# Kernel tuning notes

Measured on AMD Instinct MI355X. Metric: run time of the kernel, lower is better.

The kernel has to match this reference:

```python
import jax, jax.numpy as jnp
from jax import lax
import numpy as np

D_MODEL = 1024
BATCH = 16
SEQ = 2048
DEPTH = 2

GRID_W = 64
CTX_LEN = 256
HEAD_DIM = 64
ATT_WIDTH = D_MODEL // 2
ML_WIDTH = D_MODEL // 4
POOL_WIDTH = D_MODEL - ATT_WIDTH - ML_WIDTH
MIX_WIDTH = ATT_WIDTH + ML_WIDTH + POOL_WIDTH
ATT_HEADS = ATT_WIDTH // HEAD_DIM
ATT_KV_HEADS = ATT_HEADS // 4
KV_WIDTH = ATT_KV_HEADS * HEAD_DIM
ML_HEADS = ML_WIDTH // HEAD_DIM
POOL_WINDOWS = (2, 4, 8, 16)
POOL_GROUPS = len(POOL_WINDOWS)
POOL_GROUP_DIM = POOL_WIDTH // POOL_GROUPS
N_GATES = 4 * ML_HEADS
IN_SPLITS = (ATT_WIDTH, KV_WIDTH, KV_WIDTH, ML_WIDTH, ML_WIDTH, ML_WIDTH, ML_WIDTH, N_GATES, POOL_WIDTH)
IN_WIDTH = sum(IN_SPLITS)
IN_OFFSETS = tuple(int(o) for o in np.cumsum(IN_SPLITS)[:-1])
D_FF = -(-8 * D_MODEL // (3 * 256)) * 256
Q_BLOCK = 128
CHUNK = 128
ROPE_THETA = 10000.0
EPS = 1e-6


F32 = jnp.float32


def rms_norm(x, g):
    xf = x.astype(F32)
    y = xf * lax.rsqrt(jnp.mean(xf * xf, -1, keepdims=True) + EPS)
    return (y * g.astype(F32)).astype(x.dtype)


def axial_rope_tables(rows):
    half = HEAD_DIM // 2
    inv_freq = 1.0 / (ROPE_THETA ** (jnp.arange(0, half, 2, dtype=F32) / half))
    row = jnp.repeat(jnp.arange(rows, dtype=F32), GRID_W)
    col = jnp.tile(jnp.arange(GRID_W, dtype=F32), rows)
    a_row = row[:, None] * inv_freq
    a_col = col[:, None] * inv_freq
    ang = jnp.concatenate([a_row, a_row, a_col, a_col], -1)
    return jnp.cos(ang), jnp.sin(ang)


def apply_rope(x, cos, sin):
    q = HEAD_DIM // 4
    xr = x.reshape(x.shape[:-1] + (2, 2, q))
    rot = jnp.stack([-xr[..., 1, :], xr[..., 0, :]], -2).reshape(x.shape)
    out = x.astype(F32) * cos[:, None, :] + rot.astype(F32) * sin[:, None, :]
    return out.astype(x.dtype)


def block_attention(q, k, v):
    B, T, Hq, d = q.shape
    Hk = k.shape[2]
    G = Hq // Hk
    nb = T // Q_BLOCK
    qb = q.reshape(B, nb, Q_BLOCK, Hk, G, d).swapaxes(0, 1)
    scale = d ** -0.5

    def one_block(qi):
        s = jnp.einsum('bqhgd,bkhd->bhgqk', qi, k, preferred_element_type=F32) * scale
        p = jax.nn.softmax(s, -1).astype(v.dtype)
        return jnp.einsum('bhgqk,bkhd->bqhgd', p, v)

    o = lax.map(one_block, qb)
    return o.swapaxes(0, 1).reshape(B, T, Hq * d)


def mlstm_scan(q, k, v, log_i, log_f, state):
    B, H, T, d = q.shape
    nc = T // CHUNK

    def split(a):
        a = a.astype(F32)
        return jnp.moveaxis(a.reshape(a.shape[:2] + (nc, CHUNK) + a.shape[3:]), 2, 0)

    xs = (split(q), split(k * d ** -0.5), split(v), split(log_i), split(log_f))
    tril = jnp.tril(jnp.ones((CHUNK, CHUNK), bool))

    def step(carry, inp):
        C, n, m = carry
        qc, kc, vc, li, lf = inp
        b = jnp.cumsum(lf, -1)
        dmat = jnp.where(tril, b[..., :, None] - b[..., None, :] + li[..., None, :], -jnp.inf)
        inter = b + m[..., None]
        m_t = jnp.maximum(inter, jnp.max(dmat, -1))
        w_inter = jnp.exp(inter - m_t)
        s = jnp.einsum('bhtd,bhsd->bhts', qc, kc) * jnp.exp(dmat - m_t[..., None])
        num = w_inter[..., None] * jnp.einsum('bhvk,bhtk->bhtv', C, qc) + jnp.einsum('bhts,bhsv->bhtv', s, vc)
        den = w_inter * jnp.einsum('bhk,bhtk->bht', n, qc) + jnp.sum(s, -1)
        h = num / jnp.maximum(jnp.abs(den), jnp.exp(-m_t))[..., None]
        b_last = b[..., -1]
        g = b_last[..., None] - b + li
        m_new = jnp.maximum(b_last + m, jnp.max(g, -1))
        a = jnp.exp(b_last + m - m_new)
        wk = jnp.exp(g - m_new[..., None])
        C_new = a[..., None, None] * C + jnp.einsum('bhs,bhsv,bhsk->bhvk', wk, vc, kc)
        n_new = a[..., None] * n + jnp.einsum('bhs,bhsk->bhk', wk, kc)
        return (C_new, n_new, m_new), h

    state, hs = lax.scan(step, state, xs)
    return jnp.moveaxis(hs, 0, 2).reshape(B, H, T, d), state


def bidir_mlstm(q_c, k_c, v_c, g_c, q_l, k_l, v_l, g_l):
    B, H, _, d = q_l.shape
    zero = (jnp.zeros((B, H, d, d), F32), jnp.zeros((B, H, d), F32), jnp.zeros((B, H), F32))
    outs_c, outs_l = [], []
    for direc in range(2):
        rev = (lambda a: jnp.flip(a, 2)) if direc else (lambda a: a)
        li_c, lf_c = g_c[2 * direc], jax.nn.log_sigmoid(g_c[2 * direc + 1])
        li_l, lf_l = g_l[2 * direc], jax.nn.log_sigmoid(g_l[2 * direc + 1])
        h_c, st = mlstm_scan(rev(q_c), rev(k_c), rev(v_c), rev(li_c), rev(lf_c), zero)
        h_l, _ = mlstm_scan(rev(q_l), rev(k_l), rev(v_l), rev(li_l), rev(lf_l), st)
        outs_c.append(rev(h_c))
        outs_l.append(rev(h_l))
    return outs_c[0] + outs_c[1], outs_l[0] + outs_l[1]


def mlstm_readout(h, o_pre, ml_norm):
    B, H, T, d = h.shape
    hn = rms_norm(h.transpose(0, 2, 1, 3), ml_norm.reshape(H, d)).reshape(B, T, H * d)
    return (hn * jax.nn.sigmoid(o_pre.astype(F32))).astype(o_pre.dtype)


def pool_mix(u, pool_w, pool_scale):
    B, T, _ = u.shape
    uf = u.astype(F32)
    cs = jnp.concatenate([jnp.zeros((B, 1, POOL_WIDTH), F32), jnp.cumsum(uf, 1)], 1)
    t = jnp.arange(T)
    outs = []
    for gi, w in enumerate(POOL_WINDOWS):
        lo = jnp.maximum(t - w // 2, 0)
        hi = jnp.minimum(t + w // 2, T)
        sl = slice(gi * POOL_GROUP_DIM, (gi + 1) * POOL_GROUP_DIM)
        csg = cs[:, :, sl]
        mean = (csg[:, hi] - csg[:, lo]) / (hi - lo).astype(F32)[None, :, None]
        outs.append(mean - uf[:, :, sl])
    p = jnp.stack(outs, 2)
    y = jnp.einsum('btgi,gio->btgo', p, pool_w.astype(F32)).reshape(B, T, POOL_WIDTH)
    return (y * pool_scale.astype(F32)).astype(u.dtype)


def swiglu(h, w_g, w_u, w_d):
    return (jax.nn.silu(h @ w_g) * (h @ w_u)) @ w_d


def hybrid_layer(xl, xc, c, c_ctx, w_ada, b_ada, norm_mix, w_in, b_gates, q_norm, k_norm, ml_norm,
                 pool_w, pool_scale, w_out, norm_ffn, w_ffn_gate, w_ffn_up, w_ffn_down, cos, sin, with_ctx_out):
    B, T, _ = xl.shape
    Tc = xc.shape[1]
    mod_l = (jax.nn.silu(c) @ w_ada + b_ada)[:, None, :]
    mod_c = jax.nn.silu(c_ctx) @ w_ada + b_ada
    sh1_l, sc1_l, g1_l, sh2_l, sc2_l, g2_l = jnp.split(mod_l, 6, -1)
    sh1_c, sc1_c, g1_c, sh2_c, sc2_c, g2_c = jnp.split(mod_c, 6, -1)

    hl = rms_norm(xl, norm_mix) * (1.0 + sc1_l) + sh1_l
    hc = rms_norm(xc, norm_mix) * (1.0 + sc1_c) + sh1_c
    aq_l, ak_l, av_l, mq_l, mk_l, mv_l, mo_l, mg_l, pp_l = jnp.split(hl @ w_in, IN_OFFSETS, -1)
    aq_c, ak_c, av_c, mq_c, mk_c, mv_c, mo_c, mg_c, pp_c = jnp.split(hc @ w_in, IN_OFFSETS, -1)

    q_l = apply_rope(rms_norm(aq_l.reshape(B, T, ATT_HEADS, HEAD_DIM), q_norm), cos, sin)
    k_l = apply_rope(rms_norm(ak_l.reshape(B, T, ATT_KV_HEADS, HEAD_DIM), k_norm), cos, sin)
    v_l = av_l.reshape(B, T, ATT_KV_HEADS, HEAD_DIM)
    k_c = rms_norm(ak_c.reshape(B, Tc, ATT_KV_HEADS, HEAD_DIM), k_norm)
    v_c = av_c.reshape(B, Tc, ATT_KV_HEADS, HEAD_DIM)
    att_l = block_attention(q_l, jnp.concatenate([k_l, k_c], 1), jnp.concatenate([v_l, v_c], 1))

    def ml_heads(a, n):
        return a.reshape(B, n, ML_HEADS, HEAD_DIM).transpose(0, 2, 1, 3)

    def ml_gates(gp, n):
        return (gp + b_gates).astype(F32).reshape(B, n, 4, ML_HEADS).transpose(2, 0, 3, 1)

    hm_c, hm_l = bidir_mlstm(ml_heads(mq_c, Tc), ml_heads(mk_c, Tc), ml_heads(mv_c, Tc), ml_gates(mg_c, Tc),
                             ml_heads(mq_l, T), ml_heads(mk_l, T), ml_heads(mv_l, T), ml_gates(mg_l, T))
    ml_l = mlstm_readout(hm_l, mo_l, ml_norm)

    pool_l = pool_mix(pp_l, pool_w, pool_scale)

    xl = xl + g1_l * (jnp.concatenate([att_l, ml_l, pool_l], -1) @ w_out)
    h2l = rms_norm(xl, norm_ffn) * (1.0 + sc2_l) + sh2_l
    xl = xl + g2_l * swiglu(h2l, w_ffn_gate, w_ffn_up, w_ffn_down)

    if with_ctx_out:
        q_c = rms_norm(aq_c.reshape(B, Tc, ATT_HEADS, HEAD_DIM), q_norm)
        att_c = block_attention(q_c, k_c, v_c)
        ml_c = mlstm_readout(hm_c, mo_c, ml_norm)
        pool_c = pool_mix(pp_c, pool_w, pool_scale)
        xc = xc + g1_c * (jnp.concatenate([att_c, ml_c, pool_c], -1) @ w_out)
        h2c = rms_norm(xc, norm_ffn) * (1.0 + sc2_c) + sh2_c
        xc = xc + g2_c * swiglu(h2c, w_ffn_gate, w_ffn_up, w_ffn_down)
    return xl, xc


def setup_inputs(seed: int = 0) -> dict:
    key = jax.random.key(seed)
    ks = jax.random.split(key, 22)

    def dense(k, shape, fan_in, mult=1.0):
        return mult * jax.random.normal(k, shape, F32) * fan_in ** -0.5

    def gain(k, shape):
        return 1.0 + 0.05 * jax.random.normal(k, shape, F32)

    f_bias = jnp.linspace(3.0, 6.0, ML_HEADS, dtype=F32)
    gate_base = jnp.stack([jnp.zeros_like(f_bias), f_bias, jnp.zeros_like(f_bias), f_bias])
    b_gates = (gate_base[None] + 0.1 * jax.random.normal(ks[8], (DEPTH, 4, ML_HEADS), F32)).reshape(DEPTH, N_GATES)
    return {
        'x': jax.random.normal(ks[0], (BATCH, SEQ, D_MODEL), F32),
        'c': jax.random.normal(ks[1], (BATCH, D_MODEL), F32),
        'ctx': jax.random.normal(ks[2], (BATCH, CTX_LEN, D_MODEL), F32),
        'c_ctx': jax.random.normal(ks[3], (D_MODEL,), F32),
        'w_ada': dense(ks[4], (DEPTH, D_MODEL, 6 * D_MODEL), D_MODEL, 0.5),
        'b_ada': 0.02 * jax.random.normal(ks[5], (DEPTH, 6 * D_MODEL), F32),
        'norm_mix': gain(ks[6], (DEPTH, D_MODEL)),
        'w_in': dense(ks[7], (DEPTH, D_MODEL, IN_WIDTH), D_MODEL),
        'b_gates': b_gates,
        'q_norm': gain(ks[9], (DEPTH, HEAD_DIM)),
        'k_norm': gain(ks[10], (DEPTH, HEAD_DIM)),
        'ml_norm': gain(ks[11], (DEPTH, ML_WIDTH)),
        'pool_w': dense(ks[12], (DEPTH, POOL_GROUPS, POOL_GROUP_DIM, POOL_GROUP_DIM), POOL_GROUP_DIM),
        'pool_scale': 1.0 + 0.1 * jax.random.normal(ks[13], (DEPTH, POOL_WIDTH), F32),
        'w_out': dense(ks[14], (DEPTH, MIX_WIDTH, D_MODEL), MIX_WIDTH),
        'norm_ffn': gain(ks[15], (DEPTH, D_MODEL)),
        'w_ffn_gate': dense(ks[16], (DEPTH, D_MODEL, D_FF), D_MODEL),
        'w_ffn_up': dense(ks[17], (DEPTH, D_MODEL, D_FF), D_MODEL),
        'w_ffn_down': dense(ks[18], (DEPTH, D_FF, D_MODEL), D_FF),
        'final_norm': gain(ks[19], (D_MODEL,)),
    }


def reference(x, c, ctx, c_ctx, w_ada, b_ada, norm_mix, w_in, b_gates, q_norm, k_norm, ml_norm,
              pool_w, pool_scale, w_out, norm_ffn, w_ffn_gate, w_ffn_up, w_ffn_down, final_norm):
    ROWS = x.shape[1] // GRID_W
    cos, sin = axial_rope_tables(ROWS)
    xl, xc = x, ctx
    for layer in range(DEPTH):
        xl, xc = hybrid_layer(xl, xc, c, c_ctx, w_ada[layer], b_ada[layer], norm_mix[layer], w_in[layer],
                              b_gates[layer], q_norm[layer], k_norm[layer], ml_norm[layer], pool_w[layer],
# ... rest of the reference not shown
```

## Files before the change

kernel.hip:

```cpp
#include <hip/hip_runtime.h>
#include <hip/hip_cooperative_groups.h>
#include <hip/hip_bf16.h>
#include <cstdio>
#include <cstdint>
#include <cmath>
namespace cg = cooperative_groups;

constexpr int DMODEL = 1024, NBATCH = 16, TLAT = 2048, TCTX = 256, NLAT = NBATCH * TLAT, NCTX = NBATCH * TCTX, MTOT = NLAT + NCTX;
constexpr int N1 = 2304, DFF = 2816, NGU = 2 * DFF, TKV = TLAT + TCTX, INW = 2064;
constexpr float EPS = 1e-6f;
constexpr size_t MiB = 1u << 20;
constexpr size_t WS_CTL = 0, WS_MOD = 1 * MiB, WS_ROPE = 2 * MiB, WS_W1 = 4 * MiB, WS_WO = 13 * MiB, WS_WGU = 17 * MiB, WS_WD = 39 * MiB,
                 WS_XC = 50 * MiB, WS_XN = 66 * MiB, WS_QB = 138 * MiB, WS_KB = 174 * MiB, WS_VB = 183 * MiB, WS_MLB = 192 * MiB, WS_PZ = 264 * MiB,
                 WS_GT = 282 * MiB, WS_HS = 285 * MiB, WS_MIX = 321 * MiB, WS_HID = 138 * MiB, WS_HS1 = 393 * MiB, WS_XS = 429 * MiB, WS_END = 501 * MiB;
constexpr size_t W1_BYTES = (size_t)N1 * 1024 * 2, WO_BYTES = (size_t)1024 * 1024 * 2, WGU_BYTES = (size_t)NGU * 1024 * 2, WD_BYTES = (size_t)1024 * DFF * 2;

#define LAS __attribute__((address_space(3)))
typedef unsigned short bf16_t;
typedef float f32x4 __attribute__((ext_vector_type(4)));
typedef unsigned u32x4 __attribute__((ext_vector_type(4)));
typedef short bf16x8 __attribute__((ext_vector_type(8)));

__device__ __forceinline__ unsigned f2bf(float f) { unsigned u = __builtin_bit_cast(unsigned, f); return (u + 0x7fffu + ((u >> 16) & 1u)) >> 16; }
typedef float f32x2_hw __attribute__((ext_vector_type(2))); typedef __bf16 bf16x2_hw __attribute__((ext_vector_type(2)));
__device__ __forceinline__ unsigned pk2(float lo, float hi) { f32x2_hw v = {lo, hi}; bf16x2_hw b = __builtin_convertvector(v, bf16x2_hw); return __builtin_bit_cast(unsigned, b); }
__device__ __forceinline__ unsigned f2bf_hw(float f) { return pk2(f, 0.f) & 0xffffu; }
__device__ __forceinline__ float bf2f(unsigned v) { return __builtin_bit_cast(float, v << 16); }
__device__ __forceinline__ float silu_f(float x) { return x * __builtin_amdgcn_rcpf(1.0f + __expf(-x)); }
__device__ __forceinline__ float sigmoid_f(float x) { return __builtin_amdgcn_rcpf(1.0f + __expf(-x)); }
__device__ __forceinline__ float wave_sum(float v) {
#pragma unroll
    for (int o = 1; o < 64; o <<= 1) v += __shfl_xor(v, o);
    return v;
}
__device__ __forceinline__ int opaque_tid() { int t = threadIdx.x; asm volatile("" : "+v"(t)); return t; }
namespace pg8 {
#define PG8_LAS __attribute__((address_space(3)))
typedef unsigned short bf16_t;
typedef short bf16x8 __attribute__((ext_vector_type(8)));
typedef float f32x4 __attribute__((ext_vector_type(4)));
typedef unsigned u32x4 __attribute__((ext_vector_type(4)));
constexpr int BM = 256, BK = 64, HALF = 128, HTB = HALF * BK * 2  , STAGE_BYTES = 8 * HTB, NXCD = 8, WGM = 8;

__host__ __device__ __forceinline__ int lds_byte(int r, int c) { const int st = (r >> 4) * 2 + (c >> 5), rr = r & 15, cc = c & 31, ob = rr * 64 + cc * 2; return st * 1024 + (ob ^ (((ob >> 9) & 1) << 5)); }
__host__ __device__ __forceinline__ void stage_rc(int b, int& R, int& C) { const int st = b / 1024, sb = b % 1024, swz = sb ^ (((sb >> 9) & 1) << 5); R = (st >> 1) * 16 + swz / 64; C = (st & 1) * 32 + (swz % 64) / 2; }
__host__ __device__ __forceinline__ int perm32(int rho) { const int n = rho >> 4, i = rho & 15; return 8 * (i >> 2) + 4 * n + (i & 3); }

struct Unit { int pm, pn; };
struct Gemm { const bf16_t* A; const bf16_t* Bt; int M, N, K; int ld; };

struct StaticOrder {
    int nM, nN, nwg, G, c;
    __host__ __device__ void init(int M, int N, int G_, int c_) { nM = M / BM; nN = N / BM; nwg = nM * nN; G = G_; c = c_; }
    __host__ __device__ bool next(int i, Unit& u) const {
        const long L = (long)i * G + c; if (L >= nwg) return false;
        int wgid = (int)L; { const int q = nwg / NXCD, r = nwg % NXCD, xcd = wgid % NXCD, off = wgid / NXCD; wgid = (xcd < r ? xcd * (q + 1) : r * (q + 1) + (xcd - r) * q) + off; }
        const int nig = WGM * nN, gid = wgid / nig, fm = gid * WGM, gsz = (nM - fm) < WGM ? (nM - fm) : WGM;
        u.pm = fm + ((wgid % nig) % gsz); u.pn = (wgid % nig) / gsz; return true;
    }
    __device__ __forceinline__ void a_ready(const Unit&) const {}
    __device__ __forceinline__ void done(const Unit&) const {}
};

__device__ __forceinline__ unsigned cvt_pk_bf16(float lo, float hi) { unsigned r; asm volatile("v_cvt_pk_bf16_f32 %0, %1, %2" : "=v"(r) : "v"(lo), "v"(hi)); return r; }
typedef float f32x2 __attribute__((ext_vector_type(2)));
struct G1Order {
    StaticOrder so; int G, c, next_n, npn; int pl0, pl1, pl2, pl3, pl4, pl5, pl6, pl7;
    __device__ void init(int G_, int c_, bool layer0) { so.init(NLAT, N1, G_, c_); G = G_; c = c_;
        if (layer0) { npn = 8; pl0 = 0; pl1 = 1; pl2 = 2; pl3 = 3; pl4 = 4; pl5 = 5; pl6 = 6; pl7 = 7; }
        else { npn = 5; pl0 = 2; pl1 = 3; pl2 = 4; pl3 = 5; pl4 = 8; pl5 = 0; pl6 = 0; pl7 = 0; }
        next_n = 16 * npn; }
    __device__ bool next(int i, Unit& u) const {
        const int L = i * G + c;
        if (L < so.nwg) return so.next(i, u);
        const int e = L - so.nwg; if (e >= next_n) return false;
        const int q = e % npn; u.pm = 128 + e / npn;
        u.pn = (q == 0) ? pl0 : (q == 1) ? pl1 : (q == 2) ? pl2 : (q == 3) ? pl3 : (q == 4) ? pl4 : (q == 5) ? pl5 : (q == 6) ? pl6 : pl7; return true; }
    __device__ __forceinline__ void a_ready(const Unit&) const {}
    __device__ __forceinline__ void done(const Unit&) const {}
};
struct EpiIn {
    static constexpr bool PERM = true, AFTER_DRAIN = false;
    bf16_t *QB, *KB, *VB, *MLB, *PZ; float* GT;
    const float *qn, *kn, *bg; const float* CS;
    float c2;
    __device__ __forceinline__ void operator()(const f32x4 (&acc)[2][2][4][2], const Unit& u, int wr, int wc, int fr, int fq) const {
        const int pn = u.pn, pm = u.pm;
        const bool lat = pm < 128;
        const int rt0 = wr * 64 + fr;
        const size_t grow0 = (size_t)pm * 256 + rt0;
        const size_t kv0 = lat ? ((size_t)(pm >> 3) * TKV + (size_t)(pm & 7) * 256 + rt0) : ((size_t)(pm - 128) * TKV + TLAT + rt0);
        if (pn < 2 || (pn == 2 && wc < 2)) {
            const bool isq = pn < 2;
            const float* nw = isq ? qn : kn;
            f32x4 wv[2][2];
#pragma unroll
            for (int bj = 0; bj < 2; ++bj)
#pragma unroll
                for (int n = 0; n < 2; ++n) wv[bj][n] = *(const f32x4*)(nw + 32 * bj + 8 * fq + 4 * n);
            const float sgn = (fq < 2) ? -1.f : 1.f;
            const float osc = isq ? c2 : 1.f;
#pragma unroll
            for (int ai = 0; ai < 2; ++ai)
#pragma unroll
                for (int m = 0; m < 4; ++m) {
                    float ss = 0.f;
#pragma unroll
                    for (int bj = 0; bj < 2; ++bj)
#pragma unroll
                        for (int n = 0; n < 2; ++n) { const f32x4 v = acc[ai][bj][m][n]; ss += (v[0] * v[0] + v[1] * v[1]) + (v[2] * v[2] + v[3] * v[3]); }
                    ss += __shfl_xor(ss, 16); ss += __shfl_xor(ss, 32);
                    const float rstd = rsqrtf(ss * (1.0f / 64.0f) + EPS);
                    const int roff = ai * 128 + m * 16;
#pragma unroll
                    for (int bj = 0; bj < 2; ++bj) {
                        f32x4 y[2];
#pragma unroll
                        for (int n = 0; n < 2; ++n) y[n] = acc[ai][bj][m][n] * rstd * wv[bj][n];
                        if (lat) {
                            const int pos = (bj == 0) ? ((pm & 7) * 4 + 2 * ai + wr) : (m * 16 + fr);
                            const float* cs = CS + (size_t)pos * 32 + 16 * (fq & 1);
#pragma unroll
                            for (int n = 0; n < 2; ++n) {
                                const f32x4 t0 = *(const f32x4*)(cs + 8 * n), t1 = *(const f32x4*)(cs + 8 * n + 4);
                                f32x4 p;
                                p[0] = __shfl_xor(y[n][0], 32); p[1] = __shfl_xor(y[n][1], 32); p[2] = __shfl_xor(y[n][2], 32); p[3] = __shfl_xor(y[n][3], 32);
                                f32x4 o;
                                o[0] = y[n][0] * t0[0] + sgn * p[0] * t0[1];
                                o[1] = y[n][1] * t0[2] + sgn * p[1] * t0[3];
// ... 415 lines not shown
  for(;t+5<NT;t+=2){
    STEP(pB0,pB1,pA0,pA1,t,true,true,true);     WAIT_BAR(2); RESC(); ROT();
    STEP(pA0,pA1,pB0,pB1,t+1,true,true,true);   WAIT_BAR(2); RESC(); ROT();
  }
  #undef CMASK
  #define CMASK(P0,P1,t) do{}while(0)
  #define ENDW(tt) do{ if((tt)+3<NT){WAIT_BAR(2);} else if((tt)+2<NT){WAIT_BAR(1);} else {WAIT_BAR(0);} }while(0)
  for(;t+1<NT;t+=2){
    STEP(pB0,pB1,pA0,pA1,t,(t+3<NT),(t+1<NT),(t+1<NT));       ENDW(t);   RESC(); ROT();
    STEP(pA0,pA1,pB0,pB1,t+1,(t+4<NT),(t+2<NT),(t+2<NT));     ENDW(t+1); RESC(); ROT();
  }
  STEP(pB0,pB1,pA0,pA1,NT-1,false,false,false); RESC();
  { float sacc=pB0[0]+pB0[1]; _Pragma("unroll") for(int r=2;r<16;++r)sacc+=pB0[r]; _Pragma("unroll") for(int r=0;r<16;++r)sacc+=pB1[r]; l_reg+=sacc;
    pw0=(u32x4){PKW(pB0,0),PKW(pB0,2),PKW(pB0,4),PKW(pB0,6)};pw1=(u32x4){PKW(pB0,8),PKW(pB0,10),PKW(pB0,12),PKW(pB0,14)};pw2=(u32x4){PKW(pB1,0),PKW(pB1,2),PKW(pB1,4),PKW(pB1,6)};pw3=(u32x4){PKW(pB1,8),PKW(pB1,10),PKW(pB1,12),PKW(pB1,14)};
    SBAR(); pv(o,vb0+sl_cur,PAF(0),PAF(1),PAF(2),PAF(3)); }
  #undef PKW
  #undef PAF
  #undef VFR
  #undef PIN
  #undef MX3
  #undef GAPA
  #undef GAPB
  #undef EX
  #undef VRD
  #undef KRD
  #undef STEP
  #undef ENDW
  {auto rr=__builtin_amdgcn_permlane32_swap(__float_as_uint(l_reg),__float_as_uint(l_reg),false,false);l_reg=__uint_as_float(rr[0])+__uint_as_float(rr[1]);}
  if(hi==0)wsf[32+r32]=l_reg;asm volatile("s_waitcnt lgkmcnt(0)":::"memory");
  float rli[16];
  #pragma unroll
  for(int r=0;r<16;++r)rli[r]=__builtin_amdgcn_rcpf(wsf[32+crow(r,hi)]);
  bf16*Ow=O+(long)(wid*QBLK)*OP;
  { bf16*stg=(bf16*)(shm+LDS_OST)+wid*2048;
    #pragma unroll
    for(int r=0;r<16;++r){const int orow=crow(r,hi);
      #pragma unroll
      for(int d0=0;d0<2;++d0)stg[orow*64+d0*32+r32]=__float2bfloat16(o[d0][r]*rli[r]);}
    asm volatile("s_waitcnt lgkmcnt(0)":::"memory");
    #pragma unroll
    for(int i=0;i<4;++i){const int row=i*8+(lane>>3),ch=lane&7; const u32x4 v=*(const u32x4*)(stg+row*64+ch*8); ATTN_STORE16(Ow+(long)row*OP+ch*8,v);} }
  asm volatile("s_waitcnt lgkmcnt(0)\n\ts_barrier":::"memory");
  #undef DMA_K
  #undef DMA_V
  #undef CMASK
  #undef START
  #undef RESC
  #undef ROT
}
#undef SBAR
#undef WAIT_BAR
}
namespace ml {
constexpr int QS = 0, KS = QS + 128 * 144, VT = KS + 128 * 144, KT = VT + 64 * 272, SP = KT + 64 * 272, CB = SP + 128 * 272, GA = CB + 80 * 144, GSET = 6 * 512, END = GA + 2 * GSET;
static_assert(END <= 131072, "mlstm lds");
__device__ __forceinline__ float logsig(float x) { return fminf(x, 0.f) - __logf(1.0f + __expf(-fabsf(x))); }
#define MFMA16(a, b, c) __builtin_amdgcn_mfma_f32_16x16x32_bf16(a, b, c, 0, 0, 0)
#define ML_BAR() do { asm volatile("s_waitcnt lgkmcnt(0)" ::: "memory"); __builtin_amdgcn_s_barrier(); asm volatile("" ::: "memory"); } while (0)
#define ML_SCAN(SET, G0, G1, G2, G3) do { \
                LAS float* a_w = (LAS float*)(lds + GA + (SET) * GSET); \
                const float li0 = (G0), lf0 = logsig(G1), li1 = (G2), lf1 = logsig(G3); \
                const float ps = lf0 + lf1; float inc = ps; \
                _Pragma("unroll") for (int o = 1; o < 64; o <<= 1) { const float t = __shfl_up(inc, o); if (lane >= o) inc += t; } \
                const float b0 = (inc - ps) + lf0, b1 = b0 + lf1; \
                const float a0 = li0 - b0, a1 = li1 - b1; \
                float incm = fmaxf(a0, a1); \
                _Pragma("unroll") for (int o = 1; o < 64; o <<= 1) { const float t = __shfl_up(incm, o); if (lane >= o) incm = fmaxf(incm, t); } \
                float excm = __shfl_up(incm, 1); if (lane == 0) excm = -INFINITY; \
                const float cm0 = fmaxf(mcar, fmaxf(excm, a0)), cm1 = fmaxf(mcar, incm); \
                const float blast = __shfl(b1, 63), cmlast = __shfl(cm1, 63); \
                a_w[2 * lane] = a0; a_w[2 * lane + 1] = a1; a_w[128 + 2 * lane] = cm0; a_w[128 + 2 * lane + 1] = cm1; \
                a_w[256 + 2 * lane] = __expf(mcar - cm0); a_w[256 + 2 * lane + 1] = __expf(mcar - cm1); \
                a_w[384 + 2 * lane] = __expf(-(b0 + cm0)); a_w[384 + 2 * lane + 1] = __expf(-(b1 + cm1)); \
                a_w[512 + 2 * lane] = __expf(a0 - cmlast); a_w[512 + 2 * lane + 1] = __expf(a1 - cmlast); \
                if (lane == 0) a_w[640] = __expf(mcar - cmlast); \
                mcar = blast + cmlast; } while (0)

template <int VAR> __device__ __forceinline__ void mlstm_item(int b, int head, int dir, const bf16_t* __restrict__ MLB, const float* __restrict__ GT, bf16_t* HSd, LAS unsigned char* lds) {
    const int tid = opaque_tid(), lane = tid & 63, w = __builtin_amdgcn_readfirstlane(tid >> 6), fr = lane & 15, fq = lane >> 4;
    LAS bf16_t* Qs = (LAS bf16_t*)(lds + QS); LAS bf16_t* Ks = (LAS bf16_t*)(lds + KS); LAS bf16_t* Vt = (LAS bf16_t*)(lds + VT);
    LAS bf16_t* Kt = (LAS bf16_t*)(lds + KT); LAS bf16_t* Sp = (LAS bf16_t*)(lds + SP); LAS bf16_t* Cb = (LAS bf16_t*)(lds + CB);
    const int ntk = w & 3, mt0 = 2 * (w >> 2);
    {
        __syncthreads();
        for (int i = tid; i < 80 * 144 / 4; i += 512) ((LAS unsigned*)Cb)[i] = 0u;
        f32x4 accC[2]; accC[0] = (f32x4){0.f, 0.f, 0.f, 0.f}; accC[1] = accC[0];
        float nreg = 0.f, mcar = 0.f;
        u32x4 pq[2], pk[2], pv[2]; float pg[4];
        size_t rowbase_n;
        {
            const int ci = dir ? 1 : 0; rowbase_n = (size_t)NLAT + (size_t)b * TCTX + ci * 128;
#pragma unroll
            for (int j = 0; j < 2; ++j) { const int i = 2 * (tid & 63) + j, ch = tid >> 6; const bf16_t* src = MLB + (rowbase_n + i) * 1024 + head * 64 + ch * 8;
                pq[j] = *(const u32x4*)src; pk[j] = *(const u32x4*)(src + 256); pv[j] = *(const u32x4*)(src + 512); }
#pragma unroll
            for (int j = 0; j < 2; ++j) { const int ip = 2 * lane + j, i = dir ? 127 - ip : ip; const float* g = GT + (rowbase_n + i) * 16 + head;
                pg[2 * j] = g[8 * dir]; pg[2 * j + 1] = g[8 * dir + 4]; }
        }
        if (w == 0) ML_SCAN(0, pg[0], pg[1], pg[2], pg[3]);
        for (int cc = 0; cc < 18; ++cc) {
            const size_t rowbase = rowbase_n;
            LAS float* a_s = (LAS float*)(lds + GA + (cc & 1) * GSET); LAS float* cm_s = a_s + 128; LAS float* wi_s = a_s + 256; LAS float* emt_s = a_s + 384; LAS float* wk_s = a_s + 512; LAS float* sc_s = a_s + 640;
            ML_BAR();
            {
                const int i0 = 2 * (tid & 63), ch = tid >> 6, ipa = dir ? 127 - i0 : i0, ipb = dir ? 126 - i0 : i0 + 1, ipe = dir ? 126 - i0 : i0;
                *(LAS u32x4*)(Qs + ipa * 72 + ch * 8) = pq[0]; *(LAS u32x4*)(Qs + ipb * 72 + ch * 8) = pq[1];
                *(LAS u32x4*)(Ks + ipa * 72 + ch * 8) = pk[0]; *(LAS u32x4*)(Ks + ipb * 72 + ch * 8) = pk[1];
                const unsigned ka[4] = {pk[0].x, pk[0].y, pk[0].z, pk[0].w}, kb[4] = {pk[1].x, pk[1].y, pk[1].z, pk[1].w}, va[4] = {pv[0].x, pv[0].y, pv[0].z, pv[0].w}, vb[4] = {pv[1].x, pv[1].y, pv[1].z, pv[1].w};
#pragma unroll
                for (int e2 = 0; e2 < 4; ++e2) { if (VAR & 8) continue;
                    const unsigned kl0 = dir ? kb[e2] : ka[e2], kh0 = dir ? ka[e2] : kb[e2], vl0 = dir ? vb[e2] : va[e2], vh0 = dir ? va[e2] : vb[e2];
                    *(LAS unsigned*)(Kt + (ch * 8 + 2 * e2) * 136 + ipe) = (kl0 & 0xffffu) | (kh0 << 16);
                    *(LAS unsigned*)(Kt + (ch * 8 + 2 * e2 + 1) * 136 + ipe) = (kl0 >> 16) | (kh0 & 0xffff0000u);
                    *(LAS unsigned*)(Vt + (ch * 8 + 2 * e2) * 136 + ipe) = (vl0 & 0xffffu) | (vh0 << 16);
                    *(LAS unsigned*)(Vt + (ch * 8 + 2 * e2 + 1) * 136 + ipe) = (vl0 >> 16) | (vh0 & 0xffff0000u); }
            }
            if (cc > 0) {
#pragma unroll
                for (int i = 0; i < 2; ++i)
#pragma unroll
                    for (int j = 0; j < 4; ++j) Cb[(16 * (mt0 + i) + 4 * fq + j) * 72 + 16 * ntk + fr] = (bf16_t)f2bf_hw(accC[i][j]);
                if (w < 4 && fq == 0) Cb[64 * 72 + 16 * w + fr] = (bf16_t)f2bf_hw(nreg);
            }
            if (cc + 1 < 18) {
                const int cn = cc + 1;
                if (cn < 2) { const int ci = dir ? 1 - cn : cn; rowbase_n = (size_t)NLAT + (size_t)b * TCTX + ci * 128; }
                else { const int ci = dir ? 17 - cn : cn - 2; rowbase_n = (size_t)b * TLAT + ci * 128; }
#pragma unroll
                for (int j = 0; j < 2; ++j) { const int i = 2 * (tid & 63) + j, ch = tid >> 6; const bf16_t* src = MLB + (rowbase_n + i) * 1024 + head * 64 + ch * 8;
                    pq[j] = *(const u32x4*)src; pk[j] = *(const u32x4*)(src + 256); pv[j] = *(const u32x4*)(src + 512); }
#pragma unroll
                for (int j = 0; j < 2; ++j) { const int ip = 2 * lane + j, i = dir ? 127 - ip : ip; const float* g = GT + (rowbase_n + i) * 16 + head;
                    pg[2 * j] = g[8 * dir]; pg[2 * j + 1] = g[8 * dir + 4]; }
            }
            ML_BAR();
            if (!(VAR & 1)) {
            bf16x8 Qa[2];
            Qa[0] = *(const LAS bf16x8*)(Qs + (16 * w + fr) * 72 + 8 * fq); Qa[1] = *(const LAS bf16x8*)(Qs + (16 * w + fr) * 72 + 32 + 8 * fq);
            float cmt[4], rs[4];
#pragma unroll
            for (int j = 0; j < 4; ++j) { cmt[j] = cm_s[16 * w + 4 * fq + j]; rs[j] = 0.f; }
            for (int st = 0; st <= w; ++st) {
                const bf16x8 Kb0 = *(const LAS bf16x8*)(Ks + (16 * st + fr) * 72 + 8 * fq), Kb1 = *(const LAS bf16x8*)(Ks + (16 * st + fr) * 72 + 32 + 8 * fq);
                f32x4 S = (f32x4){0.f, 0.f, 0.f, 0.f};
                S = MFMA16(Qa[0], Kb0, S); S = MFMA16(Qa[1], Kb1, S);
                const float as = a_s[16 * st + fr];
#pragma unroll
                for (int j = 0; j < 4; ++j) { const bool ok = (st < w) || (fr <= 4 * fq + j); const float wgt = ok ? __expf(as - cmt[j]) : 0.f; const float v = S[j] * wgt;
                    rs[j] += v; Sp[(16 * w + 4 * fq + j) * 136 + 16 * st + fr] = (bf16_t)f2bf_hw(v); }
            }
            if ((w & 1) == 0) {
#pragma unroll
                for (int j = 0; j < 4; ++j) Sp[(16 * w + 4 * fq + j) * 136 + 16 * (w + 1) + fr] = (bf16_t)0;
            }
#pragma unroll
            for (int j = 0; j < 4; ++j) { rs[j] += __shfl_xor(rs[j], 1); rs[j] += __shfl_xor(rs[j], 2); rs[j] += __shfl_xor(rs[j], 4); rs[j] += __shfl_xor(rs[j], 8); }
            f32x4 hi_[4], hc[5];
#pragma unroll
            for (int nt = 0; nt < 4; ++nt) hi_[nt] = (f32x4){0.f, 0.f, 0.f, 0.f};
#pragma unroll
            for (int nt = 0; nt < 5; ++nt) hc[nt] = (f32x4){0.f, 0.f, 0.f, 0.f};
            for (int ks = 0; ks <= (w >> 1); ++ks) {
                const bf16x8 A = *(const LAS bf16x8*)(Sp + (16 * w + fr) * 136 + 32 * ks + 8 * fq);
#pragma unroll
                for (int nt = 0; nt < 4; ++nt) { const bf16x8 B = *(const LAS bf16x8*)(Vt + (16 * nt + fr) * 136 + 32 * ks + 8 * fq); hi_[nt] = MFMA16(A, B, hi_[nt]); }
            }
#pragma unroll
            for (int ks = 0; ks < 2; ++ks)
#pragma unroll
                for (int nt = 0; nt < 5; ++nt) { const bf16x8 B = *(const LAS bf16x8*)(Cb + (16 * nt + fr) * 72 + 32 * ks + 8 * fq); hc[nt] = MFMA16(Qa[ks], B, hc[nt]); }
            float hv[4][4];
#pragma unroll
            for (int j = 0; j < 4; ++j) {
                const int tl = 16 * w + 4 * fq + j;
                const float wi = wi_s[tl], em = emt_s[tl];
                const float qn = __shfl(hc[4][j], lane & 48);
                const float den = wi * qn + rs[j];
                const float inv = 1.0f / fmaxf(fabsf(den), em);
#pragma unroll
                for (int nt = 0; nt < 4; ++nt) hv[nt][j] = (wi * hc[nt][j] + hi_[nt][j]) * inv;
            }
#pragma unroll
            for (int j = 0; j < 4; ++j) { const int tl = 16 * w + 4 * fq + j; const size_t grow = rowbase + (dir ? 127 - tl : tl);
#pragma unroll
                for (int nt = 0; nt < 4; ++nt) if (!(VAR & 4)) HSd[grow * 256 + head * 64 + 16 * nt + fr] = (bf16_t)f2bf_hw(hv[nt][j]); }
            }
            if (!(VAR & 2)) {
                const float asc = sc_s[0];
                accC[0] = accC[0] * asc; accC[1] = accC[1] * asc;
                float nsum = 0.f;
#pragma unroll
                for (int ks = 0; ks < 4; ++ks) {
                    const u32x4 kb = *(const LAS u32x4*)(Kt + (16 * ntk + fr) * 136 + 32 * ks + 8 * fq);
                    const f32x4 w0 = *(const LAS f32x4*)(wk_s + 32 * ks + 8 * fq), w1 = *(const LAS f32x4*)(wk_s + 32 * ks + 8 * fq + 4);
                    const float f0 = bf2f(kb.x & 0xffffu) * w0[0], f1 = bf2f(kb.x >> 16) * w0[1], f2 = bf2f(kb.y & 0xffffu) * w0[2], f3 = bf2f(kb.y >> 16) * w0[3];
                    const float f4 = bf2f(kb.z & 0xffffu) * w1[0], f5 = bf2f(kb.z >> 16) * w1[1], f6 = bf2f(kb.w & 0xffffu) * w1[2], f7 = bf2f(kb.w >> 16) * w1[3];
                    nsum += ((f0 + f1) + (f2 + f3)) + ((f4 + f5) + (f6 + f7));
                    u32x4 pb; pb.x = pk2(f0, f1); pb.y = pk2(f2, f3); pb.z = pk2(f4, f5); pb.w = pk2(f6, f7);
                    const bf16x8 Bs = __builtin_bit_cast(bf16x8, pb);
#pragma unroll
                    for (int i = 0; i < 2; ++i) { const bf16x8 A = *(const LAS bf16x8*)(Vt + (16 * (mt0 + i) + fr) * 136 + 32 * ks + 8 * fq); accC[i] = MFMA16(A, Bs, accC[i]); }
                }
                nsum += __shfl_xor(nsum, 16); nsum += __shfl_xor(nsum, 32);
                nreg = asc * nreg + nsum;
            }
            if (w == 0 && cc + 1 < 18) ML_SCAN((cc + 1) & 1, pg[0], pg[1], pg[2], pg[3]);
        }
    }
    __syncthreads();
}
__device__ __forceinline__ void mlstm_readout_phase(bool with_ctx, const bf16_t* HS0, const bf16_t* HS1, const bf16_t* __restrict__ MLB, bf16_t* MIX, const float* __restrict__ mlw) {
    const int tid = opaque_tid(), l16 = tid & 15, sub = tid >> 4;
    const int npairs = (with_ctx ? MTOT : NLAT) * 4;
    for (int p = blockIdx.x * 32 + sub; p < npairs; p += gridDim.x * 32) {
        const size_t grow = (size_t)(p >> 2); const int head = p & 3;
        const f32x4 gw = *(const f32x4*)(mlw + head * 64 + 4 * l16);
        const size_t off = grow * 256 + head * 64 + 4 * l16;
        const unsigned long long ha = *(const unsigned long long*)(HS0 + off), hb = *(const unsigned long long*)(HS1 + off);
        const f32x4 h = (f32x4){bf2f((unsigned)ha & 0xffffu) + bf2f((unsigned)hb & 0xffffu), bf2f(((unsigned)ha) >> 16) + bf2f(((unsigned)hb) >> 16),
                                bf2f((unsigned)(ha >> 32) & 0xffffu) + bf2f((unsigned)(hb >> 32) & 0xffffu), bf2f((unsigned)(ha >> 48)) + bf2f((unsigned)(hb >> 48))};
        const unsigned long long mo = *(const unsigned long long*)(MLB + grow * 1024 + 768 + head * 64 + 4 * l16);
        float ss = (h[0] * h[0] + h[1] * h[1]) + (h[2] * h[2] + h[3] * h[3]);
        ss += __shfl_xor(ss, 1); ss += __shfl_xor(ss, 2); ss += __shfl_xor(ss, 4); ss += __shfl_xor(ss, 8);
        const float rstd = rsqrtf(ss * (1.0f / 64.0f) + EPS);
        const unsigned mlo = (unsigned)mo, mhi = (unsigned)(mo >> 32);
        const float y0 = h[0] * rstd * gw[0] * sigmoid_f(bf2f(mlo & 0xffffu)), y1 = h[1] * rstd * gw[1] * sigmoid_f(bf2f(mlo >> 16));
        const float y2 = h[2] * rstd * gw[2] * sigmoid_f(bf2f(mhi & 0xffffu)), y3 = h[3] * rstd * gw[3] * sigmoid_f(bf2f(mhi >> 16));
        *(unsigned long long*)(MIX + grow * 1024 + 512 + head * 64 + 4 * l16) = (unsigned long long)pk2(y0, y1) | ((unsigned long long)pk2(y2, y3) << 32);
    }
}
#undef MFMA16
#undef ML_BAR
#undef ML_SCAN
}

__device__ __forceinline__ void pool_item(int u, const bf16_t* __restrict__ PZ, bf16_t* MIX, LAS unsigned char* lds) {
    const int tid = opaque_tid();
    const int r0 = u * 128;
    const int seq0 = (r0 < NLAT) ? (r0 / TLAT) * TLAT : NLAT + ((r0 - NLAT) / TCTX) * TCTX;
    const int len = (r0 < NLAT) ? TLAT : TCTX;
    const int tb = r0 - seq0;
    LAS u32x4* tile = (LAS u32x4*)lds;
#pragma unroll
    for (int q = 0; q < 9; ++q) { const int e = tid + 512 * q, row = e >> 5, ch = e & 31, t = tb - 8 + row;
        u32x4 v = (u32x4){0u, 0u, 0u, 0u};
        if (t >= 0 && t < len) v = *(const u32x4*)(PZ + (size_t)(seq0 + t) * 256 + ch * 8);
        tile[e] = v; }
    __syncthreads();
    const int ch = tid & 31, run = tid >> 5, half = 1 << (ch >> 3);
    float s[8];
#pragma unroll
    for (int e = 0; e < 8; ++e) s[e] = 0.f;
#define POOL_ACC(ROW, SGN) do { const u32x4 v_ = tile[(ROW) * 32 + ch]; \
        s[0] += (SGN) * bf2f(v_.x & 0xffffu); s[1] += (SGN) * bf2f(v_.x >> 16); s[2] += (SGN) * bf2f(v_.y & 0xffffu); s[3] += (SGN) * bf2f(v_.y >> 16); \
        s[4] += (SGN) * bf2f(v_.z & 0xffffu); s[5] += (SGN) * bf2f(v_.z >> 16); s[6] += (SGN) * bf2f(v_.w & 0xffffu); s[7] += (SGN) * bf2f(v_.w >> 16); } while (0)
    const int tl0 = run * 8;
    for (int k = -half; k < half; ++k) POOL_ACC(tl0 + 8 + k, 1.0f);
#pragma unroll
    for (int i = 0; i < 8; ++i) {
// ... 279 lines not shown
__device__ __forceinline__ void norm_phase_bf(const bf16_t* xs, const float* gw, const float* mod, int sh_off, int sc_off, bf16_t* XN, int nrows, const float* part = nullptr, int nsplit = 0, const float* pgate = nullptr, const float* cbase = nullptr, bf16_t* xs_w = nullptr) {
    const int tid = opaque_tid(), lane = tid & 63, gwv = blockIdx.x * 8 + (tid >> 6), NGW = gridDim.x * 8;
    const int per = (nrows + NGW - 1) / NGW;
    int cur = -1; f32x4 mul[4], add[4];
    for (int q = 0; q < per; ++q) {
        const int row = gwv * per + q; if (row >= nrows) break;
        const int mr = row < NLAT ? row / TLAT : 16;
        if (mr != cur) { cur = mr; const float* mp = mod + (size_t)mr * 6144;
#pragma unroll
            for (int j = 0; j < 4; ++j) { const int c = 8 * lane + 512 * (j >> 1) + 4 * (j & 1); const f32x4 g = *(const f32x4*)(gw + c), s = *(const f32x4*)(mp + sc_off + c); mul[j] = g * (s + 1.0f); add[j] = *(const f32x4*)(mp + sh_off + c); } }
        const bf16_t* xr = xs + (size_t)row * 1024;
        f32x4 v[4]; float ss = 0.f;
#pragma unroll
        for (int j = 0; j < 2; ++j) { const u32x4 w = *(const u32x4*)(xr + 8 * lane + 512 * j);
            v[2 * j] = (f32x4){bf2f(w.x & 0xffffu), bf2f(w.x >> 16), bf2f(w.y & 0xffffu), bf2f(w.y >> 16)}; v[2 * j + 1] = (f32x4){bf2f(w.z & 0xffffu), bf2f(w.z >> 16), bf2f(w.w & 0xffffu), bf2f(w.w >> 16)}; }
        if (part && row >= NLAT) {
#pragma unroll
            for (int j = 0; j < 4; ++j) { const int c = 8 * lane + 512 * (j >> 1) + 4 * (j & 1); f32x4 s = (f32x4){0.f, 0.f, 0.f, 0.f};
                if (cbase) v[j] = *(const f32x4*)(cbase + (size_t)(row - NLAT) * 1024 + c);
                for (int k = 0; k < nsplit; ++k) s += *(const f32x4*)(part + ((size_t)k * NCTX + (row - NLAT)) * 1024 + c);
                v[j] += *(const f32x4*)(pgate + c) * s; }
            if (xs_w) {
#pragma unroll
                for (int j = 0; j < 2; ++j) { u32x4 o; o.x = pk2(v[2 * j][0], v[2 * j][1]); o.y = pk2(v[2 * j][2], v[2 * j][3]); o.z = pk2(v[2 * j + 1][0], v[2 * j + 1][1]); o.w = pk2(v[2 * j + 1][2], v[2 * j + 1][3]);
                    *(u32x4*)(xs_w + (size_t)row * 1024 + 8 * lane + 512 * j) = o; } } }
#pragma unroll
        for (int j = 0; j < 4; ++j) ss += (v[j][0] * v[j][0] + v[j][1] * v[j][1]) + (v[j][2] * v[j][2] + v[j][3] * v[j][3]);
        const float rstd = rsqrtf(wave_sum(ss) * (1.0f / 1024.0f) + EPS);
#pragma unroll
        for (int j = 0; j < 2; ++j) { const f32x4 y0 = v[2 * j] * rstd * mul[2 * j] + add[2 * j], y1 = v[2 * j + 1] * rstd * mul[2 * j + 1] + add[2 * j + 1];
            u32x4 o; o.x = pk2(y0[0], y0[1]); o.y = pk2(y0[2], y0[3]); o.z = pk2(y1[0], y1[1]); o.w = pk2(y1[2], y1[3]);
            *(u32x4*)(XN + (size_t)row * 1024 + 8 * lane + 512 * j) = o; }
    }
}
__device__ __forceinline__ void final_norm_phase(float* x, const float* gw) {
    const int tid = opaque_tid(), lane = tid & 63, gwv = blockIdx.x * 8 + (tid >> 6), NGW = gridDim.x * 8;
    f32x4 g[4];
#pragma unroll
    for (int j = 0; j < 4; ++j) g[j] = *(const f32x4*)(gw + 4 * lane + 256 * j);
    for (int row = gwv; row < NLAT; row += NGW) {
        float* xr = x + (size_t)row * 1024; f32x4 v[4]; float ss = 0.f;
#pragma unroll
        for (int j = 0; j < 4; ++j) { v[j] = *(const f32x4*)(xr + 4 * lane + 256 * j); ss += (v[j][0] * v[j][0] + v[j][1] * v[j][1]) + (v[j][2] * v[j][2] + v[j][3] * v[j][3]); }
        const float rstd = rsqrtf(wave_sum(ss) * (1.0f / 1024.0f) + EPS);
#pragma unroll
        for (int j = 0; j < 4; ++j) *(f32x4*)(xr + 4 * lane + 256 * j) = v[j] * rstd * g[j];
    }
}

__global__ void __launch_bounds__(512, 2) fwd_megakernel(Args a) {
    extern __shared__ __attribute__((aligned(16))) unsigned char lds_raw[];
    LAS unsigned char* lds = (LAS unsigned char*)lds_raw;
    unsigned char* ws = a.ws;
    const int tid = opaque_tid();
    float* MOD = (float*)(ws + WS_MOD);
    bf16_t* XN = (bf16_t*)(ws + WS_XN); bf16_t* QB = (bf16_t*)(ws + WS_QB); bf16_t* KB = (bf16_t*)(ws + WS_KB); bf16_t* VB = (bf16_t*)(ws + WS_VB);
    bf16_t* MLB = (bf16_t*)(ws + WS_MLB); bf16_t* PZ = (bf16_t*)(ws + WS_PZ); float* GT = (float*)(ws + WS_GT); bf16_t* HS = (bf16_t*)(ws + WS_HS); bf16_t* HS1 = (bf16_t*)(ws + WS_HS1);
    bf16_t* MIX = (bf16_t*)(ws + WS_MIX); bf16_t* HID = (bf16_t*)(ws + WS_HID); bf16_t* XS = (bf16_t*)(ws + WS_XS);
    unsigned* ctl = (unsigned*)(ws + WS_CTL);
    LAS int* item_s = (LAS int*)(lds + 131072 + 1024);
    volatile LAS unsigned* bst = (volatile LAS unsigned*)(lds + 131072 + 2048);
    if (tid < 4) bst[tid] = 0u;
    __syncthreads();
    XcdBarrier xbar = xcd_barrier_post(ctl + 4096, bst);
#define GSYNC() xcd_barrier(xbar)

    for (int rp = 0; rp < REP_PRO; ++rp) { prologue(a, lds, rp == 0 ? 7 : PRO_MASK);
    GSYNC(); }

    for (int l = 0; l < 2; ++l) {
        const float* xl_in = a.in[I_X];
        const float* xc_in = a.in[I_CTX];
        const float* modl = MOD + (size_t)l * 17 * 6144;
        for (int rp = 0; rp < REP_N1; ++rp) { if (l == 0) norm_phase(xl_in, xc_in, a.in[I_NMIX] + l * 1024, modl, 0, 1024, XN, MTOT); else norm_phase_bf(XS, a.in[I_NMIX] + l * 1024, modl, 0, 1024, XN, MTOT, (const float*)(ws + WS_MIX + 32 * MiB), 2, MOD + (size_t)16 * 6144 + 5120);
        if (l == 0) ctx_gates_phase(xc_in, a.in[I_NMIX], modl + 16 * 6144, a.in[I_WIN], a.in[I_BG], GT, lds);
        for (int rs = 0; rs < REP_SYNC; ++rs) GSYNC(); }
        for (int rp = 0; rp < REP_G1; ++rp) {
            pg8::Gemm g{XN, (const bf16_t*)(ws + WS_W1 + l * W1_BYTES), MTOT, N1, 1024}; pg8::G1Order S; S.init(gridDim.x, (int)blockIdx.x, l == 0);
            pg8::EpiIn E{QB, KB, VB, MLB, PZ, GT, a.in[I_QN] + l * 64, a.in[I_KN] + l * 64, a.in[I_BG] + l * 16, (const float*)(ws + WS_ROPE), attn_body::C2};
            pg8::gemm_phase<pg8::EpiIn, pg8::G1Order, true, true>(lds, g, S, E);
        GSYNC(); }
        for (int rp = 0; rp < REP_MIX; ++rp) {
            const int n_ml = 128 * ML_DUP, n_al = 1024 * AL_DUP, n_ac = (l == 0) ? 128 : 0, n_pool = (l == 0) ? 288 : 256, n_all = n_ml + n_al + n_ac + n_pool;
            for (;;) {
                __syncthreads();
                if (tid == 0) item_s[0] = (int)atomicAdd(ctl + 64 * (l * 4 + rp), 1u);
                __syncthreads();
                int it = item_s[0];
                if (it >= n_all) break;
                const int cmask = (rp == 0) ? 15 : MIXREP_MASK;
                if (it < n_ml) { if (!(cmask & 1)) continue; const int itm = it & 127, mb = itm >> 3, mh = (itm >> 1) & 3, md = itm & 1;
                    if (rp == 0) ml::mlstm_item<0>(mb, mh, md, MLB, GT, md ? HS1 : HS, lds); else ml::mlstm_item<ML_VAR>(mb, mh, md, MLB, GT, md ? HS1 : HS, lds);
                    continue; }
                it -= n_ml;
                if (it < n_al) { if (!(cmask & 2)) continue; const int b = (it >> 6) & 15, h = (it >> 3) & 7, qb = it & 7;
                    attn_body::attn_unit<8>((const attn_body::bf16*)(QB + ((size_t)b * TLAT + qb * 256) * 512 + h * 64), (const attn_body::bf16*)(KB + (size_t)b * TKV * 128 + (h >> 2) * 64),
                                            (const attn_body::bf16*)(VB + (size_t)b * TKV * 128 + (h >> 2) * 64), (attn_body::bf16*)(MIX + ((size_t)b * TLAT + qb * 256) * 1024 + h * 64), TKV / 64, (char*)lds_raw);
                    continue; }
                it -= n_al;
                if (it < n_ac) { if (!(cmask & 4)) continue; const int b = it >> 3, h = it & 7;
                    attn_body::attn_unit<8>((const attn_body::bf16*)(QB + ((size_t)NLAT + b * TCTX) * 512 + h * 64), (const attn_body::bf16*)(KB + ((size_t)b * TKV + TLAT) * 128 + (h >> 2) * 64),
                                            (const attn_body::bf16*)(VB + ((size_t)b * TKV + TLAT) * 128 + (h >> 2) * 64), (attn_body::bf16*)(MIX + ((size_t)NLAT + b * TCTX) * 1024 + h * 64), TCTX / 64, (char*)lds_raw);
                    continue; }
                it -= n_ac;
                if (cmask & 8) pool_item(it, PZ, MIX, lds);
            }
        GSYNC(); }
// ... 50 lines not shown
```

Before: 2.376 ms.

## Fold mLSTM key gate weights into staged keys and compute normalizer via MFMA

```diff
diff --git a/kernel.hip b/kernel.hip
--- a/kernel.hip
+++ b/kernel.hip
@@ -74,7 +74,7 @@
         const int L = i * G + c;
         if (L < so.nwg) return so.next(i, u);
         const int e = L - so.nwg; if (e >= next_n) return false;
-        const int q = e % npn; u.pm = 128 + e / npn;
+        const int d = (npn == 8) ? (e >> 3) : ((e * 52429) >> 18); const int q = e - d * npn; u.pm = 128 + d;
         u.pn = (q == 0) ? pl0 : (q == 1) ? pl1 : (q == 2) ? pl2 : (q == 3) ? pl3 : (q == 4) ? pl4 : (q == 5) ? pl5 : (q == 6) ? pl6 : pl7; return true; }
     __device__ __forceinline__ void a_ready(const Unit&) const {}
     __device__ __forceinline__ void done(const Unit&) const {}
@@ -596,7 +596,7 @@
 #undef WAIT_BAR
 }
 namespace ml {
-constexpr int QS = 0, KS = QS + 128 * 144, VT = KS + 128 * 144, KT = VT + 64 * 272, SP = KT + 64 * 272, CB = SP + 128 * 272, GA = CB + 80 * 144, GSET = 6 * 512, END = GA + 2 * GSET;
+constexpr int QS = 0, KS = QS + 128 * 144, VT = KS + 128 * 144, KT = VT + 80 * 272, SP = KT + 64 * 272, CB = SP + 128 * 272, GA = CB + 80 * 144, GSET = 6 * 512, END = GA + 2 * GSET;
 static_assert(END <= 131072, "mlstm lds");
 __device__ __forceinline__ float logsig(float x) { return fminf(x, 0.f) - __logf(1.0f + __expf(-fabsf(x))); }
 #define MFMA16(a, b, c) __builtin_amdgcn_mfma_f32_16x16x32_bf16(a, b, c, 0, 0, 0)
@@ -628,20 +628,19 @@
     {
         __syncthreads();
         for (int i = tid; i < 80 * 144 / 4; i += 512) ((LAS unsigned*)Cb)[i] = 0u;
+        for (int i = tid; i < 16 * 136 / 2; i += 512) ((LAS unsigned*)(Vt + 64 * 136))[i] = (i < 68) ? 0x3f803f80u : 0u;
+        f32x4 accN = (f32x4){0.f, 0.f, 0.f, 0.f};
         f32x4 accC[2]; accC[0] = (f32x4){0.f, 0.f, 0.f, 0.f}; accC[1] = accC[0];
-        float nreg = 0.f, mcar = 0.f;
-        u32x4 pq[2], pk[2], pv[2]; float pg[4];
+        float mcar = 0.f;
+        u32x4 pq[2], pk[2], pv[2];
         size_t rowbase_n;
         {
             const int ci = dir ? 1 : 0; rowbase_n = (size_t)NLAT + (size_t)b * TCTX + ci * 128;
 #pragma unroll
             for (int j = 0; j < 2; ++j) { const int i = 2 * (tid & 63) + j, ch = tid >> 6; const bf16_t* src = MLB + (rowbase_n + i) * 1024 + head * 64 + ch * 8;
                 pq[j] = *(const u32x4*)src; pk[j] = *(const u32x4*)(src + 256); pv[j] = *(const u32x4*)(src + 512); }
-#pragma unroll
-            for (int j = 0; j < 2; ++j) { const int ip = 2 * lane + j, i = dir ? 127 - ip : ip; const float* g = GT + (rowbase_n + i) * 16 + head;
-                pg[2 * j] = g[8 * dir]; pg[2 * j + 1] = g[8 * dir + 4]; }
         }
-        if (w == 0) ML_SCAN(0, pg[0], pg[1], pg[2], pg[3]);
+        if (w == 0) { const float* ga_ = GT + (rowbase_n + (dir ? 127 - 2 * lane : 2 * lane)) * 16 + head + 8 * dir; const float* gb_ = GT + (rowbase_n + (dir ? 126 - 2 * lane : 2 * lane + 1)) * 16 + head + 8 * dir; const float g0_ = ga_[0], g1_ = ga_[4], g2_ = gb_[0], g3_ = gb_[4]; ML_SCAN(0, g0_, g1_, g2_, g3_); }
         for (int cc = 0; cc < 18; ++cc) {
             const size_t rowbase = rowbase_n;
             LAS float* a_s = (LAS float*)(lds + GA + (cc & 1) * GSET); LAS float* cm_s = a_s + 128; LAS float* wi_s = a_s + 256; LAS float* emt_s = a_s + 384; LAS float* wk_s = a_s + 512; LAS float* sc_s = a_s + 640;
@@ -651,11 +650,12 @@
                 *(LAS u32x4*)(Qs + ipa * 72 + ch * 8) = pq[0]; *(LAS u32x4*)(Qs + ipb * 72 + ch * 8) = pq[1];
                 *(LAS u32x4*)(Ks + ipa * 72 + ch * 8) = pk[0]; *(LAS u32x4*)(Ks + ipb * 72 + ch * 8) = pk[1];
                 const unsigned ka[4] = {pk[0].x, pk[0].y, pk[0].z, pk[0].w}, kb[4] = {pk[1].x, pk[1].y, pk[1].z, pk[1].w}, va[4] = {pv[0].x, pv[0].y, pv[0].z, pv[0].w}, vb[4] = {pv[1].x, pv[1].y, pv[1].z, pv[1].w};
+                const float wkl = wk_s[ipe], wkh = wk_s[ipe + 1];
 #pragma unroll
                 for (int e2 = 0; e2 < 4; ++e2) { if (VAR & 8) continue;
                     const unsigned kl0 = dir ? kb[e2] : ka[e2], kh0 = dir ? ka[e2] : kb[e2], vl0 = dir ? vb[e2] : va[e2], vh0 = dir ? va[e2] : vb[e2];
-                    *(LAS unsigned*)(Kt + (ch * 8 + 2 * e2) * 136 + ipe) = (kl0 & 0xffffu) | (kh0 << 16);
-                    *(LAS unsigned*)(Kt + (ch * 8 + 2 * e2 + 1) * 136 + ipe) = (kl0 >> 16) | (kh0 & 0xffff0000u);
+                    *(LAS unsigned*)(Kt + (ch * 8 + 2 * e2) * 136 + ipe) = pk2(bf2f(kl0 & 0xffffu) * wkl, bf2f(kh0 & 0xffffu) * wkh);
+                    *(LAS unsigned*)(Kt + (ch * 8 + 2 * e2 + 1) * 136 + ipe) = pk2(bf2f(kl0 >> 16) * wkl, bf2f(kh0 >> 16) * wkh);
                     *(LAS unsigned*)(Vt + (ch * 8 + 2 * e2) * 136 + ipe) = (vl0 & 0xffffu) | (vh0 << 16);
                     *(LAS unsigned*)(Vt + (ch * 8 + 2 * e2 + 1) * 136 + ipe) = (vl0 >> 16) | (vh0 & 0xffff0000u); }
             }
@@ -664,7 +664,7 @@
                 for (int i = 0; i < 2; ++i)
 #pragma unroll
                     for (int j = 0; j < 4; ++j) Cb[(16 * (mt0 + i) + 4 * fq + j) * 72 + 16 * ntk + fr] = (bf16_t)f2bf_hw(accC[i][j]);
-                if (w < 4 && fq == 0) Cb[64 * 72 + 16 * w + fr] = (bf16_t)f2bf_hw(nreg);
+                if (w < 4 && fq == 0) Cb[64 * 72 + 16 * w + fr] = (bf16_t)f2bf_hw(accN[0]);
             }
             if (cc + 1 < 18) {
                 const int cn = cc + 1;
@@ -673,9 +673,6 @@
 #pragma unroll
                 for (int j = 0; j < 2; ++j) { const int i = 2 * (tid & 63) + j, ch = tid >> 6; const bf16_t* src = MLB + (rowbase_n + i) * 1024 + head * 64 + ch * 8;
                     pq[j] = *(const u32x4*)src; pk[j] = *(const u32x4*)(src + 256); pv[j] = *(const u32x4*)(src + 512); }
-#pragma unroll
-                for (int j = 0; j < 2; ++j) { const int ip = 2 * lane + j, i = dir ? 127 - ip : ip; const float* g = GT + (rowbase_n + i) * 16 + head;
-                    pg[2 * j] = g[8 * dir]; pg[2 * j + 1] = g[8 * dir + 4]; }
             }
             ML_BAR();
             if (!(VAR & 1)) {
@@ -731,24 +728,16 @@
             }
             if (!(VAR & 2)) {
                 const float asc = sc_s[0];
-                accC[0] = accC[0] * asc; accC[1] = accC[1] * asc;
-                float nsum = 0.f;
+                accC[0] = accC[0] * asc; accC[1] = accC[1] * asc; accN = accN * asc;
 #pragma unroll
                 for (int ks = 0; ks < 4; ++ks) {
-                    const u32x4 kb = *(const LAS u32x4*)(Kt + (16 * ntk + fr) * 136 + 32 * ks + 8 * fq);
-                    const f32x4 w0 = *(const LAS f32x4*)(wk_s + 32 * ks + 8 * fq), w1 = *(const LAS f32x4*)(wk_s + 32 * ks + 8 * fq + 4);
-                    const float f0 = bf2f(kb.x & 0xffffu) * w0[0], f1 = bf2f(kb.x >> 16) * w0[1], f2 = bf2f(kb.y & 0xffffu) * w0[2], f3 = bf2f(kb.y >> 16) * w0[3];
-                    const float f4 = bf2f(kb.z & 0xffffu) * w1[0], f5 = bf2f(kb.z >> 16) * w1[1], f6 = bf2f(kb.w & 0xffffu) * w1[2], f7 = bf2f(kb.w >> 16) * w1[3];
-                    nsum += ((f0 + f1) + (f2 + f3)) + ((f4 + f5) + (f6 + f7));
-                    u32x4 pb; pb.x = pk2(f0, f1); pb.y = pk2(f2, f3); pb.z = pk2(f4, f5); pb.w = pk2(f6, f7);
-                    const bf16x8 Bs = __builtin_bit_cast(bf16x8, pb);
+                    const bf16x8 Bs = *(const LAS bf16x8*)(Kt + (16 * ntk + fr) * 136 + 32 * ks + 8 * fq);
 #pragma unroll
                     for (int i = 0; i < 2; ++i) { const bf16x8 A = *(const LAS bf16x8*)(Vt + (16 * (mt0 + i) + fr) * 136 + 32 * ks + 8 * fq); accC[i] = MFMA16(A, Bs, accC[i]); }
+                    if (w < 4) { const bf16x8 A1 = *(const LAS bf16x8*)(Vt + (64 + fr) * 136 + 32 * ks + 8 * fq); accN = MFMA16(A1, Bs, accN); }
                 }
-                nsum += __shfl_xor(nsum, 16); nsum += __shfl_xor(nsum, 32);
-                nreg = asc * nreg + nsum;
             }
-            if (w == 0 && cc + 1 < 18) ML_SCAN((cc + 1) & 1, pg[0], pg[1], pg[2], pg[3]);
+            if (w == 0 && cc + 1 < 18) { const float* ga_ = GT + (rowbase_n + (dir ? 127 - 2 * lane : 2 * lane)) * 16 + head + 8 * dir; const float* gb_ = GT + (rowbase_n + (dir ? 126 - 2 * lane : 2 * lane + 1)) * 16 + head + 8 * dir; const float g0_ = ga_[0], g1_ = ga_[4], g2_ = gb_[0], g3_ = gb_[4]; ML_SCAN((cc + 1) & 1, g0_, g1_, g2_, g3_); }
         }
     }
     __syncthreads();
@@ -1134,7 +1123,7 @@
     extern __shared__ __attribute__((aligned(16))) unsigned char lds_raw[];
     LAS unsigned char* lds = (LAS unsigned char*)lds_raw;
     unsigned char* ws = a.ws;
-    const int tid = opaque_tid();
+    const int tid = threadIdx.x;
     float* MOD = (float*)(ws + WS_MOD);
     bf16_t* XN = (bf16_t*)(ws + WS_XN); bf16_t* QB = (bf16_t*)(ws + WS_QB); bf16_t* KB = (bf16_t*)(ws + WS_KB); bf16_t* VB = (bf16_t*)(ws + WS_VB);
     bf16_t* MLB = (bf16_t*)(ws + WS_MLB); bf16_t* PZ = (bf16_t*)(ws + WS_PZ); float* GT = (float*)(ws + WS_GT); bf16_t* HS = (bf16_t*)(ws + WS_HS); bf16_t* HS1 = (bf16_t*)(ws + WS_HS1);
```

Result: no change. 2.365 ms (-0.4%).
